# Kernel optimization log

Hardware: AMD Instinct MI355X
Metric: run time of the kernel (lower is better)

## Reference

```python
"""Hybrid bidirectional encoder trunk (Hymba-style parallel head groups).

Each layer: RMSNorm -> one combined input projection whose columns are split among
  A) chunked gMLP spatial gating (6 heads x 128 ch, 128-position chunks, full 128x128 W_s),
  B) FNet Fourier mixing (4 groups x 128 ch, Re of orthonormal 2-D DFT over (positions, group channels)),
  C) bidirectional S5 diagonal SSM (48 groups x 16 ch, 64 complex states per group, ZOH,
     associative scan each direction, Re(C h) + D u, then GELU + sigmoid GLU),
per-mixer output RMSNorm, concat -> one output projection -> residual; then RMSNorm -> SwiGLU FFN -> residual.
Final RMSNorm. Two request batches share all weights.
Inputs: x_prompt (BATCH, SEQ, D_MODEL), x_sample (DEC_BATCH, DEC_SEQ, D_MODEL).
Outputs: (y_prompt (BATCH, SEQ, D_MODEL), y_sample (DEC_BATCH, DEC_SEQ, D_MODEL)).
"""
import math
import jax, jax.numpy as jnp
from jax import lax

D_MODEL = 2048
BATCH = 4
SEQ = 4096
DEPTH = 2
DEC_BATCH = 2
DEC_SEQ = 4096

MIX_WIDTH = D_MODEL
A_HEADS = 6
A_HEAD_DIM = 128
A_WIDTH = A_HEADS * A_HEAD_DIM
CHUNK = 128
B_HEADS = 4
B_HEAD_DIM = 128
B_WIDTH = B_HEADS * B_HEAD_DIM
C_WIDTH = MIX_WIDTH - A_WIDTH - B_WIDTH
C_GROUP = 16
C_GROUPS = C_WIDTH // C_GROUP
C_STATE = 64
IN_WIDTH = 2 * A_WIDTH + B_WIDTH + C_WIDTH
D_FF = -(-8 * D_MODEL // (3 * 256)) * 256
EPS = 1e-6


def rms_norm(x, g):
    xf = x.astype(jnp.float32)
    y = xf * lax.rsqrt(jnp.mean(xf * xf, axis=-1, keepdims=True) + EPS)
    return (y * g.astype(jnp.float32)).astype(x.dtype)


def gmlp_mixer(z, v_gain, w_s, b_s):
    nb, s, _ = z.shape
    z = jax.nn.gelu(z)
    u, v = jnp.split(z, 2, axis=-1)
    v = rms_norm(v.reshape(nb, s, A_HEADS, A_HEAD_DIM), v_gain.reshape(A_HEADS, A_HEAD_DIM))
    vc = v.reshape(nb, s // CHUNK, CHUNK, A_HEADS, A_HEAD_DIM)
    mixed = jnp.einsum('hqk,bnkhd->bnqhd', w_s, vc) + b_s.T[None, None, :, :, None]
    return u * mixed.reshape(nb, s, A_WIDTH)


def fourier_mixer(z):
    nb, s, _ = z.shape
    zh = z.reshape(nb, s, B_HEADS, B_HEAD_DIM).astype(jnp.float32)
    f = jnp.fft.fft2(zh, axes=(1, 3), norm='ortho').real
    return f.reshape(nb, s, B_WIDTH).astype(z.dtype)


def _complex_diag_scan(a_re, a_im, x_re, x_im, reverse):
    def combine(e1, e2):
        a1r, a1i, x1r, x1i = e1
        a2r, a2i, x2r, x2i = e2
        return (a2r * a1r - a2i * a1i,
                a2r * a1i + a2i * a1r,
                a2r * x1r - a2i * x1i + x2r,
                a2r * x1i + a2i * x1r + x2i)
    ar = jnp.broadcast_to(a_re, x_re.shape)
    ai = jnp.broadcast_to(a_im, x_re.shape)
    _, _, hr, hi = lax.associative_scan(combine, (ar, ai, x_re, x_im), axis=1, reverse=reverse)
    return hr, hi


def s5_mixer(z, lam_re, lam_im, log_step, b_re, b_im, c_re, c_im, d_skip, w_glu, b_glu):
    nb, s, _ = z.shape
    f32 = jnp.float32
    u = z.reshape(nb, s, C_GROUPS, C_GROUP).astype(f32)
    lr = lam_re.astype(f32)
    li = lam_im.astype(f32)
    step = jnp.exp(log_step.astype(f32))[..., None]
    mag = jnp.exp(lr * step)
    ab_re = mag * jnp.cos(li * step)
    ab_im = mag * jnp.sin(li * step)
    den = lr * lr + li * li
    nr = ab_re - 1.0
    q_re = (nr * lr + ab_im * li) / den
    q_im = (ab_im * lr - nr * li) / den
    br = b_re.astype(f32)[None]
    bi = b_im.astype(f32)[None]
    bb_re = q_re[..., None] * br - q_im[..., None] * bi
    bb_im = q_re[..., None] * bi + q_im[..., None] * br
    h_re = 0.0
    h_im = 0.0
    for t, rev in ((0, False), (1, True)):
        xr = jnp.einsum('bsgc,gpc->bsgp', u, bb_re[t])
        xi = jnp.einsum('bsgc,gpc->bsgp', u, bb_im[t])
        hr, hi = _complex_diag_scan(ab_re[t], ab_im[t], xr, xi, rev)
        h_re = h_re + hr
        h_im = h_im + hi
    y = (jnp.einsum('bsgp,gcp->bsgc', h_re, c_re.astype(f32))
         - jnp.einsum('bsgp,gcp->bsgc', h_im, c_im.astype(f32))
         + d_skip.astype(f32).reshape(C_GROUPS, C_GROUP) * u)
    y = jax.nn.gelu(y.reshape(nb, s, C_WIDTH)).astype(z.dtype)
    return y * jax.nn.sigmoid(y @ w_glu + b_glu)


def trunk(x, p):
    for l in range(DEPTH):
        h = rms_norm(x, p['norm1_g'][l])
        zin = h @ p['w_in'][l]
        za = zin[..., :2 * A_WIDTH]
        zb = zin[..., 2 * A_WIDTH:2 * A_WIDTH + B_WIDTH]
        zc = zin[..., 2 * A_WIDTH + B_WIDTH:]
        ya = gmlp_mixer(za, p['a_v_g'][l], p['a_ws'][l], p['a_bs'][l])
        yb = fourier_mixer(zb)
        yc = s5_mixer(zc, p['c_lam_re'][l], p['c_lam_im'][l], p['c_log_step'][l],
                      p['c_b_re'][l], p['c_b_im'][l], p['c_c_re'][l], p['c_c_im'][l],
                      p['c_d'][l], p['c_w_glu'][l], p['c_b_glu'][l])
        og = p['out_norm_g'][l]
        y = jnp.concatenate([
            rms_norm(ya, og[:A_WIDTH]),
            rms_norm(yb, og[A_WIDTH:A_WIDTH + B_WIDTH]),
            rms_norm(yc, og[A_WIDTH + B_WIDTH:])], axis=-1)
        x = x + y @ p['w_out'][l]
        h = rms_norm(x, p['norm2_g'][l])
        x = x + (jax.nn.silu(h @ p['w_gate'][l]) * (h @ p['w_up'][l])) @ p['w_down'][l]
    return rms_norm(x, p['final_g'])


def setup_inputs(seed: int = 0) -> dict:
    key = jax.random.key(seed)
    k = jax.random.split(key, 24)
    f32 = jnp.float32
    nrm = lambda kk, shape, scale: jax.random.normal(kk, shape, f32) * scale
    n_idx = jnp.arange(C_STATE, dtype=f32)
    return {
        'x_prompt': nrm(k[0], (BATCH, SEQ, D_MODEL), 1.0),
        'x_sample': nrm(k[1], (DEC_BATCH, DEC_SEQ, D_MODEL), 1.0),
        'norm1_g': 1.0 + nrm(k[2], (DEPTH, D_MODEL), 0.02),
        'w_in': nrm(k[3], (DEPTH, D_MODEL, IN_WIDTH), D_MODEL ** -0.5),
        'a_v_g': 1.0 + nrm(k[4], (DEPTH, A_WIDTH), 0.02),
        'a_ws': nrm(k[5], (DEPTH, A_HEADS, CHUNK, CHUNK), 0.5 * CHUNK ** -0.5),
        'a_bs': 1.0 + nrm(k[6], (DEPTH, A_HEADS, CHUNK), 0.02),
        'c_lam_re': -0.5 + nrm(k[7], (DEPTH, 2, C_GROUPS, C_STATE), 0.01),
        'c_lam_im': math.pi * n_idx + nrm(k[8], (DEPTH, 2, C_GROUPS, C_STATE), 0.01),
        'c_log_step': jax.random.uniform(k[9], (DEPTH, 2, C_GROUPS), f32, math.log(1e-3), math.log(1e-1)),
        'c_b_re': nrm(k[10], (DEPTH, C_GROUPS, C_STATE, C_GROUP), (2 * C_GROUP) ** -0.5),
        'c_b_im': nrm(k[11], (DEPTH, C_GROUPS, C_STATE, C_GROUP), (2 * C_GROUP) ** -0.5),
        'c_c_re': nrm(k[12], (DEPTH, C_GROUPS, C_GROUP, C_STATE), C_STATE ** -0.5),
        'c_c_im': nrm(k[13], (DEPTH, C_GROUPS, C_GROUP, C_STATE), C_STATE ** -0.5),
        'c_d': nrm(k[14], (DEPTH, C_WIDTH), 1.0),
        'c_w_glu': nrm(k[15], (DEPTH, C_WIDTH, C_WIDTH), C_WIDTH ** -0.5),
        'c_b_glu': nrm(k[16], (DEPTH, C_WIDTH), 0.02),
        'out_norm_g': 1.0 + nrm(k[17], (DEPTH, MIX_WIDTH), 0.02),
        'w_out': nrm(k[18], (DEPTH, MIX_WIDTH, D_MODEL), MIX_WIDTH ** -0.5),
        'norm2_g': 1.0 + nrm(k[19], (DEPTH, D_MODEL), 0.02),
        'w_gate': nrm(k[20], (DEPTH, D_MODEL, D_FF), D_MODEL ** -0.5),
        'w_up': nrm(k[21], (DEPTH, D_MODEL, D_FF), D_MODEL ** -0.5),
        'w_down': nrm(k[22], (DEPTH, D_FF, D_MODEL), D_FF ** -0.5),
        'final_g': 1.0 + nrm(k[23], (D_MODEL,), 0.02),
    }


def reference(x_prompt, x_sample, norm1_g, w_in, a_v_g, a_ws, a_bs, c_lam_re, c_lam_im,
              c_log_step, c_b_re, c_b_im, c_c_re, c_c_im, c_d, c_w_glu, c_b_glu,
              out_norm_g, w_out, norm2_g, w_gate, w_up, w_down, final_g):
    p = dict(norm1_g=norm1_g, w_in=w_in, a_v_g=a_v_g, a_ws=a_ws, a_bs=a_bs,
             c_lam_re=c_lam_re, c_lam_im=c_lam_im, c_log_step=c_log_step,
             c_b_re=c_b_re, c_b_im=c_b_im, c_c_re=c_c_re, c_c_im=c_c_im, c_d=c_d,
             c_w_glu=c_w_glu, c_b_glu=c_b_glu, out_norm_g=out_norm_g, w_out=w_out,
             norm2_g=norm2_g, w_gate=w_gate, w_up=w_up, w_down=w_down, final_g=final_g)
    y_prompt = trunk(x_prompt, p)
    y_sample = trunk(x_sample, p)
    return (y_prompt, y_sample)
```

## Files before the change

### kernel.hip

```cpp
#include <hip/hip_runtime.h>
#include <hip/hip_cooperative_groups.h>
#include <cstdio>
#include <cstdint>
namespace cg = cooperative_groups;

#ifndef MK_ONE_LAUNCH
#define MK_ONE_LAUNCH 1
#endif

#define LAS __attribute__((address_space(3)))
typedef unsigned short bf16_t;
typedef short bf16x8 __attribute__((ext_vector_type(8)));
typedef float f32x4 __attribute__((ext_vector_type(4)));
typedef float f32x2 __attribute__((ext_vector_type(2)));
typedef unsigned u32x4 __attribute__((ext_vector_type(4)));
typedef unsigned u32x2 __attribute__((ext_vector_type(2)));

constexpr int T = 24576, DM = 2048, NBATCH = 6, SEQ = 4096, DFF = 5632, INW = 2816;
constexpr int NGRP = 48, NCHUNK = T / 32;
constexpr float EPS = 1e-6f;
constexpr int NTHREADS = 512;
constexpr int LDS_BYTES = 131072 + 1024;

constexpr size_t WS_WINAC = 0;
// ... 27 lines not shown
struct Args { const float* in[24]; float* out; unsigned char* ws; int ph_lo, ph_hi; };

__device__ __forceinline__ int tid_l() { int t = threadIdx.x; asm volatile("" : "+v"(t)); return t; }
__device__ __forceinline__ unsigned cvt_pk_bf16(float lo, float hi) { unsigned r; asm("v_cvt_pk_bf16_f32 %0, %1, %2" : "=v"(r) : "v"(lo), "v"(hi)); return r; }
__device__ __forceinline__ float bf_lo(unsigned w) { return __uint_as_float(w << 16); }
__device__ __forceinline__ float bf_hi(unsigned w) { return __uint_as_float(w & 0xffff0000u); }
__device__ __forceinline__ bf16_t f2bf(float f) { return (bf16_t)(cvt_pk_bf16(f, 0.f) & 0xffffu); }
__device__ __forceinline__ float sigmoid_f(float v) { return __builtin_amdgcn_rcpf(1.0f + __builtin_amdgcn_exp2f(-1.4426950409f * v)); }
__device__ __forceinline__ float gelu_tanh(float x) { const float z = x * (1.5957691216f + 0.0713548163f * x * x); return x * sigmoid_f(z); }
__device__ __forceinline__ float wave_sum(float v) {
#pragma unroll
    for (int o = 32; o >= 1; o >>= 1) v += __shfl_xor(v, o);
    return v;
}

namespace pg8 {
constexpr int BM = 256, BK = 64, HALF = 128, HTB = HALF * BK * 2, STAGE_BYTES = 8 * HTB, NXCD = 8, WGM = 8;
__device__ __forceinline__ int lds_byte(int r, int c) { const int st = (r >> 4) * 2 + (c >> 5), rr = r & 15, cc = c & 31, ob = rr * 64 + cc * 2; return st * 1024 + (ob ^ (((ob >> 9) & 1) << 5)); }
__device__ __forceinline__ void stage_rc(int b, int& R, int& C) { const int st = b / 1024, sb = b % 1024, swz = sb ^ (((sb >> 9) & 1) << 5); R = (st >> 1) * 16 + swz / 64; C = (st & 1) * 32 + (swz % 64) / 2; }
__device__ __forceinline__ int perm32(int rho) { const int n = rho >> 4, i = rho & 15; return 8 * (i >> 2) + 4 * n + (i & 3); }

struct Unit { const char* A; const char* B; int pm, pn, grp; };
struct Sched {
    const char* A; const char* B; long gsA, gsB; int lda, ldb, nM, nN, nG, G, c, bmap;
    __device__ __forceinline__ bool next(int i, Unit& u) const {
        const int nwg = nM * nN;
        const long L = (long)i * G + c; if (c < 0 || L >= (long)nwg * nG) return false;
        const int grp = (int)(L / nwg); int wgid = (int)(L - (long)grp * nwg);
        { const int q = nwg / NXCD, r = nwg % NXCD, xcd = wgid % NXCD, off = wgid / NXCD; wgid = (xcd < r ? xcd * (q + 1) : r * (q + 1) + (xcd - r) * q) + off; }
        const int nig = WGM * nN, gid = wgid / nig, fm = gid * WGM, gsz = (nM - fm) < WGM ? (nM - fm) : WGM;
        u.pm = fm + ((wgid % nig) % gsz); u.pn = (wgid % nig) / gsz; u.grp = grp;
        u.A = A + (size_t)grp * gsA + (size_t)u.pm * 512 * lda; u.B = B + (size_t)grp * gsB + (bmap ? (size_t)((u.pn >> 4) * 4096 + (u.pn & 15) * 16) * 2 * ldb : (size_t)u.pn * 512 * ldb);
        return true;
    }
};

template <class Epi>
__device__ __forceinline__ void gemm_phase(LAS unsigned char* lds, const Sched& S, const int K, const Epi& E) {
    int tid = threadIdx.x; asm volatile("" : "+v"(tid));
    const int wid = __builtin_amdgcn_readfirstlane(tid >> 6), lane = tid & 63, wr = wid >> 2, wc = wid & 3, fr = lane & 15, fq = lane >> 4;
    const int nt = K / BK;
    unsigned voffA[2], voffB[2];
#pragma unroll
    for (int i = 0; i < 2; ++i) { int R, C; stage_rc(tid * 16 + i * 8192, R, C); const int Rb = Epi::PERM ? ((R & ~31) + perm32(R & 31)) : R;
        const int RbT = Epi::BMAP ? ((Rb >> 4) + 256 * (Rb & 15)) : Rb;
        voffA[i] = (unsigned)(R * S.lda + C) * 2u; voffB[i] = (unsigned)(RbT * S.ldb + C) * 2u; }
    const size_t kstep = (size_t)(BK * 2);
    const size_t hstepA = (size_t)HALF * S.lda * 2, hstepB = (size_t)(Epi::BMAP ? 8 : HALF) * S.ldb * 2;
    const unsigned ldsw = (unsigned)wid * 1024u;
    const int aoff = lds_byte(wr * 64 + fr, fq * 8), boff = lds_byte(wc * 32 + fr, fq * 8);
#define PG8_SA(b, h) (((b) * 2 + (h)) * HTB)
#define PG8_SB(b, h) ((4 + (b) * 2 + (h)) * HTB)
#define PG8_STAGE(bufoff, gbase, voff) do { _Pragma("unroll") for (int _i = 0; _i < 2; ++_i) \
// ... 130 lines not shown
#pragma unroll
                    for (int n = 0; n < 2; ++n) *(f32x4*)(rowp + bj * 128 + n * 16) = acc[ai][bj][m][n]; }
    } };
struct EpiYc { static constexpr bool PERM = true; static constexpr int BMAP = 0; bf16_t* ycpre;
    __device__ __forceinline__ void operator()(AccRef acc, const Unit& u, int wr, int wc, int fr, int fq) const {
        const int row0 = u.pm * 256 + wr * 64 + fr, col0 = u.pn * 256 + wc * 32 + 8 * fq;
#pragma unroll
        for (int ai = 0; ai < 2; ++ai)
#pragma unroll
            for (int m = 0; m < 4; ++m) { const int n = row0 + ai * 128 + m * 16;
#pragma unroll
                for (int bj = 0; bj < 2; ++bj) { const int col = col0 + bj * 128, i = col >> 4, c0 = col & 15;
                    *(u32x4*)(ycpre + ((size_t)(n * 32 + i) * 768 + u.grp * 16 + c0)) = pack8(gelu4(acc[ai][bj][m][0]), gelu4(acc[ai][bj][m][1])); } }
    } };
struct EpiGlu { static constexpr bool PERM = true; static constexpr int BMAP = 0; const bf16_t* ycpre; const float* bias; bf16_t* y;
    __device__ __forceinline__ void operator()(AccRef acc, const Unit& u, int wr, int wc, int fr, int fq) const {
        const int row0 = u.pm * 256 + wr * 64 + fr, col0 = u.pn * 256 + wc * 32 + 8 * fq;
        f32x4 bv[2][2];
#pragma unroll
        for (int bj = 0; bj < 2; ++bj)
#pragma unroll
            for (int n = 0; n < 2; ++n) bv[bj][n] = *(const f32x4*)(bias + col0 + bj * 128 + 4 * n);
#pragma unroll
        for (int ai = 0; ai < 2; ++ai)
#pragma unroll
            for (int m = 0; m < 4; ++m) { const size_t t = (size_t)(row0 + ai * 128 + m * 16);
#pragma unroll
                for (int bj = 0; bj < 2; ++bj) { const int col = col0 + bj * 128;
                    const u32x4 yc = *(const u32x4*)(ycpre + t * 768 + col);
                    const f32x4 v0 = acc[ai][bj][m][0] + bv[bj][0], v1 = acc[ai][bj][m][1] + bv[bj][1];
                    const f32x4 o0 = (f32x4){bf_lo(yc.x) * sigmoid_f(v0[0]), bf_hi(yc.x) * sigmoid_f(v0[1]), bf_lo(yc.y) * sigmoid_f(v0[2]), bf_hi(yc.y) * sigmoid_f(v0[3])};
                    const f32x4 o1 = (f32x4){bf_lo(yc.z) * sigmoid_f(v1[0]), bf_hi(yc.z) * sigmoid_f(v1[1]), bf_lo(yc.w) * sigmoid_f(v1[2]), bf_hi(yc.w) * sigmoid_f(v1[3])};
                    *(u32x4*)(y + t * 2048 + 1280 + col) = pack8(o0, o1); } }
    } };
struct EpiRes { static constexpr bool PERM = false; static constexpr int BMAP = 0; float* x; const float* r0; const float* r1adj;
    __device__ __forceinline__ void operator()(AccRef acc, const Unit& u, int wr, int wc, int fr, int fq) const {
        const int row0 = u.pm * 256 + wr * 64 + fr, col0 = u.pn * 256 + wc * 32 + 4 * fq;
        const float* sb = u.pm < 64 ? r0 : r1adj;
#pragma unroll
        for (int ai = 0; ai < 2; ++ai) {
            const size_t off = (size_t)(row0 + ai * 128) * 2048 + col0;
            f32x4 ld[4][2][2];
#pragma unroll
            for (int m = 0; m < 4; ++m)
#pragma unroll
                for (int bj = 0; bj < 2; ++bj)
#pragma unroll
                    for (int n = 0; n < 2; ++n) ld[m][bj][n] = *(const f32x4*)(sb + off + (size_t)m * 16 * 2048 + bj * 128 + n * 16);
#pragma unroll
            for (int m = 0; m < 4; ++m)
#pragma unroll
                for (int bj = 0; bj < 2; ++bj)
#pragma unroll
                    for (int n = 0; n < 2; ++n) *(f32x4*)(x + off + (size_t)m * 16 * 2048 + bj * 128 + n * 16) = ld[m][bj][n] + acc[ai][bj][m][n];
            asm volatile("" ::: "memory"); }
    } };
// ... 140 lines not shown
        for (int c = 0; c < 16; ++c) { const double br = (double)a.in[10][((l * 48 + g) * 64 + p) * 16 + c], bi = (double)a.in[11][((l * 48 + g) * 64 + p) * 16 + c];
            bbr[(p * 16 + c) * 2] = (float)(qr * br - qi * bi); bbr[(p * 16 + c) * 2 + 1] = (float)(qr * bi + qi * br); }
    }
    for (int idx = tid; idx < 1024; idx += NTHREADS) { const int c = idx >> 6, p = idx & 63;
        ccx[idx * 2] = a.in[12][((l * 48 + g) * 16 + c) * 64 + p]; ccx[idx * 2 + 1] = a.in[13][((l * 48 + g) * 16 + c) * 64 + p]; }
    __syncthreads();
    for (int idx = tid; idx < 8192; idx += NTHREADS) { const int t = idx >> 10, cp = idx & 1023, p = idx & 63;
        const float Cr = ccx[cp * 2], Ci = ccx[cp * 2 + 1], wr_ = ap8[(t * 64 + p) * 2], wi_ = ap8[(t * 64 + p) * 2 + 1];
        cw[idx * 2] = Cr * wr_ - Ci * wi_; cw[idx * 2 + 1] = Cr * wi_ + Ci * wr_; }
    __syncthreads();
#pragma unroll
    for (int k = 0; k < 4; ++k) { const int o = tid + k * NTHREADS, t = o >> 8, c = (o >> 4) & 15, c2 = o & 15;
        float s = 0.f;
        for (int p = 0; p < 64; ++p) s += cw[((t * 16 + c) * 64 + p) * 2] * bbr[(p * 16 + c2) * 2] - cw[((t * 16 + c) * 64 + p) * 2 + 1] * bbr[(p * 16 + c2) * 2 + 1];
        KTp[((size_t)((g * 2 + dir) * 32 + tb * 8 + t)) * 256 + c * 16 + c2] = s; }
    __syncthreads();
}
__device__ __forceinline__ void s5_te(const Args& a, int l, int task) {
    const int tid = tid_l(), g = task >> 2, qd = task & 3, r = tid >> 2, sub = tid & 3, i = qd * 8 + (r >> 4), c = r & 15;
    const float* KTp = (const float*)(a.ws + WS_KT); const float* APWp = (const float*)(a.ws + WS_APW);
    bf16_t* rowp = (bf16_t*)(a.ws + WS_TE) + ((size_t)g * 512 + i * 16 + c) * 768;
    const float dsk = a.in[14][l * 768 + g * 16 + c];
    const float* kf = KTp + (size_t)((g * 2 + 0) * 32) * 256 + c * 16; const float* kb = KTp + (size_t)((g * 2 + 1) * 32) * 256 + c * 16;
#pragma unroll 2
    for (int jj = 0; jj < 8; ++jj) { const int j = sub * 8 + jj;
        f32x4 v[4];
        if (j < i) {
#pragma unroll
            for (int q = 0; q < 4; ++q) v[q] = *(const f32x4*)(kf + (i - j) * 256 + q * 4);
        } else if (j > i) {
#pragma unroll
            for (int q = 0; q < 4; ++q) v[q] = *(const f32x4*)(kb + (j - i) * 256 + q * 4);
        } else {
#pragma unroll
            for (int q = 0; q < 4; ++q) { v[q] = *(const f32x4*)(kf + q * 4) + *(const f32x4*)(kb + q * 4);
#pragma unroll
                for (int e = 0; e < 4; ++e) v[q][e] += (q * 4 + e == c) ? dsk : 0.f; }
        }
        *(u32x4*)(rowp + j * 16) = pack8(v[0], v[1]); *(u32x4*)(rowp + j * 16 + 8) = pack8(v[2], v[3]); }
    { const int dir = sub >> 1, p0 = (sub & 1) * 32, e = dir == 0 ? i + 1 : 32 - i;
      const float* cr = a.in[12] + ((l * 48 + g) * 16 + c) * 64 + p0; const float* ci = a.in[13] + ((l * 48 + g) * 16 + c) * 64 + p0;
      const float* aw = APWp + ((size_t)((g * 2 + dir) * 33 + e) * 64 + p0) * 2;
#pragma unroll 2
      for (int p4 = 0; p4 < 32; p4 += 4) { const f32x4 Cr = *(const f32x4*)(cr + p4), Ci = *(const f32x4*)(ci + p4), w0 = *(const f32x4*)(aw + p4 * 2), w1 = *(const f32x4*)(aw + p4 * 2 + 4);
          u32x4 ww; ww.x = cvt_pk_bf16(Cr[0] * w0[0] - Ci[0] * w0[1], -(Cr[0] * w0[1] + Ci[0] * w0[0])); ww.y = cvt_pk_bf16(Cr[1] * w0[2] - Ci[1] * w0[3], -(Cr[1] * w0[3] + Ci[1] * w0[2]));
          ww.z = cvt_pk_bf16(Cr[2] * w1[0] - Ci[2] * w1[1], -(Cr[2] * w1[1] + Ci[2] * w1[0])); ww.w = cvt_pk_bf16(Cr[3] * w1[2] - Ci[3] * w1[3], -(Cr[3] * w1[3] + Ci[3] * w1[2]));
          *(u32x4*)(rowp + 512 + dir * 128 + (p0 + p4) * 2) = ww; } }
}

__device__ __forceinline__ void winbf_task(LAS unsigned char* lds, const float* w_in_l, bf16_t* dst, int task) {
    const int tid = tid_l(), g = task & 3, k0 = (task >> 2) * 64;
    LAS float* Wt = (LAS float*)lds;
    LAS float* tc = Wt + 64 * 128; LAS float* ts = tc + 128;
    { const int k = tid >> 3, c16 = (tid & 7) * 16; const float* s = w_in_l + (size_t)(k0 + k) * INW + 1536 + g * 128 + c16;
#pragma unroll
      for (int q = 0; q < 4; ++q) *(LAS f32x4*)(Wt + k * 128 + c16 + q * 4) = *(const f32x4*)(s + q * 4); }
    if (tid < 128) { float sn, cs; sincospif((float)tid * (1.0f / 64.0f), &sn, &cs); tc[tid] = cs; ts[tid] = sn; }
    __syncthreads();
    const int cp = tid & 127, kq = tid >> 7;
    float aC[16], aS[16];
#pragma unroll
    for (int kk = 0; kk < 16; ++kk) { aC[kk] = 0.f; aS[kk] = 0.f; }
    for (int c = 0; c < 128; ++c) { const int idx = (c * cp) & 127; const float vc = tc[idx], vs = ts[idx];
#pragma unroll
        for (int kk = 0; kk < 16; ++kk) { const float w = Wt[(kq * 16 + kk) * 128 + c]; aC[kk] += w * vc; aS[kk] += w * vs; } }
    bf16_t* dc = dst + (size_t)(g * 128 + cp) * 2048 + k0 + kq * 16; bf16_t* ds = dst + (size_t)(512 + g * 128 + cp) * 2048 + k0 + kq * 16;
    u32x4 w; w.x = cvt_pk_bf16(aC[0], aC[1]); w.y = cvt_pk_bf16(aC[2], aC[3]); w.z = cvt_pk_bf16(aC[4], aC[5]); w.w = cvt_pk_bf16(aC[6], aC[7]); *(u32x4*)dc = w;
    w.x = cvt_pk_bf16(aC[8], aC[9]); w.y = cvt_pk_bf16(aC[10], aC[11]); w.z = cvt_pk_bf16(aC[12], aC[13]); w.w = cvt_pk_bf16(aC[14], aC[15]); *(u32x4*)(dc + 8) = w;
    w.x = cvt_pk_bf16(aS[0], aS[1]); w.y = cvt_pk_bf16(aS[2], aS[3]); w.z = cvt_pk_bf16(aS[4], aS[5]); w.w = cvt_pk_bf16(aS[6], aS[7]); *(u32x4*)ds = w;
    w.x = cvt_pk_bf16(aS[8], aS[9]); w.y = cvt_pk_bf16(aS[10], aS[11]); w.z = cvt_pk_bf16(aS[12], aS[13]); w.w = cvt_pk_bf16(aS[14], aS[15]); *(u32x4*)(ds + 8) = w;
    __syncthreads();
}

__device__ __forceinline__ void d256_gen(bf16_t* d256, int bx, int G) {
    for (int idx = bx * NTHREADS + tid_l(); idx < 256 * 512; idx += G * NTHREADS) { const int k1 = idx >> 9, ri = (idx >> 8) & 1, n1 = idx & 255, e = (n1 * k1) & 255;
        float sn, cs; sincospif((float)e * (1.0f / 128.0f), &sn, &cs);
        d256[idx] = f2bf((ri == 0 ? cs : -sn) * 0.0013810679320049757f); }
}
__device__ __forceinline__ void fft16_pass(LAS unsigned char* lds, const bf16_t* zf2, bf16_t* vt, int bx, int G) {
    const int tid = tid_l();
    LAS float* tw = (LAS float*)lds;
    for (int i = tid; i < 4096; i += NTHREADS) { float sn, cs; sincospif((float)i * (1.0f / 2048.0f), &sn, &cs); tw[2 * i] = cs; tw[2 * i + 1] = sn; }
    __syncthreads();
    const int n1 = tid & 255, sub = tid >> 8;
    for (int task = bx * 2 + sub; task < 3072; task += G * 2) {
        const bf16_t* src = zf2 + ((size_t)task * 256 + n1) * 32;
        const u32x4 w0 = *(const u32x4*)src, w1 = *(const u32x4*)(src + 8), w2 = *(const u32x4*)(src + 16), w3 = *(const u32x4*)(src + 24);
        float zr[16], zi[16];
#pragma unroll
        for (int e = 0; e < 4; ++e) { zr[2 * e] = bf_lo(w0[e]); zr[2 * e + 1] = bf_hi(w0[e]); zr[8 + 2 * e] = bf_lo(w1[e]); zr[8 + 2 * e + 1] = bf_hi(w1[e]);
                                      zi[2 * e] = bf_lo(w2[e]); zi[2 * e + 1] = bf_hi(w2[e]); zi[8 + 2 * e] = bf_lo(w3[e]); zi[8 + 2 * e + 1] = bf_hi(w3[e]); }
        float Ar[4][4], Ai[4][4];
#pragma unroll
        for (int q = 0; q < 4; ++q) {
            const float s0r = zr[q] + zr[8 + q], s0i = zi[q] + zi[8 + q], s1r = zr[q] - zr[8 + q], s1i = zi[q] - zi[8 + q];
            const float s2r = zr[4 + q] + zr[12 + q], s2i = zi[4 + q] + zi[12 + q], s3r = zr[4 + q] - zr[12 + q], s3i = zi[4 + q] - zi[12 + q];
            Ar[q][0] = s0r + s2r; Ai[q][0] = s0i + s2i; Ar[q][2] = s0r - s2r; Ai[q][2] = s0i - s2i;
            Ar[q][1] = s1r - s3i; Ai[q][1] = s1i + s3r; Ar[q][3] = s1r + s3i; Ai[q][3] = s1i - s3r; }
        const float c1 = 0.9238795325f, s1 = 0.3826834324f, c2 = 0.7071067812f;
#define CMUL(xr, xi, cr, ci) { const float t_ = xr * (cr) - xi * (ci); xi = xr * (ci) + xi * (cr); xr = t_; }
        CMUL(Ar[1][1], Ai[1][1], c1, s1) CMUL(Ar[1][2], Ai[1][2], c2, c2) CMUL(Ar[1][3], Ai[1][3], s1, c1)
        CMUL(Ar[2][1], Ai[2][1], c2, c2) CMUL(Ar[2][2], Ai[2][2], 0.f, 1.f) CMUL(Ar[2][3], Ai[2][3], -c2, c2)
        CMUL(Ar[3][1], Ai[3][1], s1, c1) CMUL(Ar[3][2], Ai[3][2], -c2, c2) CMUL(Ar[3][3], Ai[3][3], -c1, -s1)
#undef CMUL
        float xr[16], xi[16];
#pragma unroll
        for (int r = 0; r < 4; ++r) {
            const float s0r = Ar[0][r] + Ar[2][r], s0i = Ai[0][r] + Ai[2][r], s1r = Ar[0][r] - Ar[2][r], s1i = Ai[0][r] - Ai[2][r];
            const float s2r = Ar[1][r] + Ar[3][r], s2i = Ai[1][r] + Ai[3][r], s3r = Ar[1][r] - Ar[3][r], s3i = Ai[1][r] - Ai[3][r];
            xr[r] = s0r + s2r; xi[r] = s0i + s2i; xr[r + 8] = s0r - s2r; xi[r + 8] = s0i - s2i;
            xr[r + 4] = s1r - s3i; xi[r + 4] = s1i + s3r; xr[r + 12] = s1r + s3i; xi[r + 12] = s1i - s3r; }
        const int b = task >> 9, gc = task & 511;
        bf16_t* dst = vt + ((size_t)(b * 16) * 512 + gc) * 512 + n1;
#pragma unroll
        for (int k2 = 0; k2 < 16; ++k2) { const int idx = (n1 * k2) & 4095; const float c = tw[2 * idx], sn = tw[2 * idx + 1];
            dst[(size_t)k2 * 512 * 512] = f2bf(xr[k2] * c - xi[k2] * sn); dst[(size_t)k2 * 512 * 512 + 256] = f2bf(xr[k2] * sn + xi[k2] * c); }
    }
    __syncthreads();
}

template <int MODE>
__device__ __forceinline__ void rms_rows(const float* xp, const float* xs, float* xres, const float* gain, bf16_t* outb, int bx, int G) {
    const int tid = tid_l(), lane = tid & 63, wave = tid >> 6;
    f32x4 gv[8];
#pragma unroll
    for (int it = 0; it < 8; ++it) gv[it] = *(const f32x4*)(gain + it * 256 + lane * 4);
    for (int row = bx * 8 + wave; row < T; row += G * 8) {
        const float* src = MODE == 0 ? (row < 16384 ? xp + (size_t)row * 2048 : xs + (size_t)(row - 16384) * 2048) : xres + (size_t)row * 2048;
        f32x4 v[8]; float ss = 0.f;
#pragma unroll
        for (int it = 0; it < 8; ++it) { v[it] = *(const f32x4*)(src + it * 256 + lane * 4); ss += v[it][0] * v[it][0] + v[it][1] * v[it][1] + v[it][2] * v[it][2] + v[it][3] * v[it][3]; }
        ss = wave_sum(ss);
        const float r = 1.0f / sqrtf(ss * (1.0f / 2048.0f) + EPS);
#pragma unroll
        for (int it = 0; it < 8; ++it) {
            const f32x4 o = v[it] * r * gv[it];
            if (MODE == 2) *(f32x4*)(xres + (size_t)row * 2048 + it * 256 + lane * 4) = o;
            else { u32x2 w; w.x = cvt_pk_bf16(o[0], o[1]); w.y = cvt_pk_bf16(o[2], o[3]); *(u32x2*)(outb + (size_t)row * 2048 + it * 256 + lane * 4) = w; }
        }
    }
}

__device__ __forceinline__ void outnorm_rows(bf16_t* y, const float* og, int bx, int G) {
    const int tid = tid_l(), lane = tid & 63, wave = tid >> 6;
    for (int row = (bx * 8 + wave) * 2; row < T; row += G * 16) {
        u32x4 w[2][4]; float ss[2][3];
#pragma unroll
        for (int rr = 0; rr < 2; ++rr)
#pragma unroll
            for (int it = 0; it < 4; ++it) w[rr][it] = *(const u32x4*)(y + (size_t)(row + rr) * 2048 + (it * 64 + lane) * 8);
#pragma unroll
        for (int rr = 0; rr < 2; ++rr) { ss[rr][0] = 0.f; ss[rr][1] = 0.f; ss[rr][2] = 0.f;
#pragma unroll
            for (int it = 0; it < 4; ++it) { const int ch = it * 64 + lane; float s = 0.f;
#pragma unroll
                for (int q = 0; q < 4; ++q) { const float a0 = bf_lo(w[rr][it][q]), a1 = bf_hi(w[rr][it][q]); s += a0 * a0 + a1 * a1; }
                const int seg = ch < 96 ? 0 : (ch < 160 ? 1 : 2);
                ss[rr][0] += seg == 0 ? s : 0.f; ss[rr][1] += seg == 1 ? s : 0.f; ss[rr][2] += seg == 2 ? s : 0.f; }
            ss[rr][0] = wave_sum(ss[rr][0]); ss[rr][1] = wave_sum(ss[rr][1]); ss[rr][2] = wave_sum(ss[rr][2]); }
#pragma unroll
        for (int rr = 0; rr < 2; ++rr) {
            const float r0 = 1.0f / sqrtf(ss[rr][0] * (1.0f / 768.0f) + EPS), r1 = 1.0f / sqrtf(ss[rr][1] * (1.0f / 512.0f) + EPS), r2 = 1.0f / sqrtf(ss[rr][2] * (1.0f / 768.0f) + EPS);
// ... 24 lines not shown
      for (int q = 0; q < 4; ++q)
#pragma unroll
          for (int e = 0; e < 4; ++e) { const int d = dq + q * 8 + e * 2;
              vT[d * 136 + k] = f2bf(bf_lo(w[q][e]) * r * vg[h * 128 + d]); vT[(d + 1) * 136 + k] = f2bf(bf_hi(w[q][e]) * r * vg[h * 128 + d + 1]); } }
    __syncthreads();
    const int q0 = (wid >> 1) * 32, d0 = (wid & 1) * 64;
    f32x4 acc[2][4];
#pragma unroll
    for (int mq = 0; mq < 2; ++mq)
#pragma unroll
        for (int nd = 0; nd < 4; ++nd) acc[mq][nd] = (f32x4){0.f, 0.f, 0.f, 0.f};
#pragma unroll
    for (int ks = 0; ks < 4; ++ks) {
        bf16x8 af[2], bfr[4];
#pragma unroll
        for (int mq = 0; mq < 2; ++mq) af[mq] = *(const bf16x8*)(wsb + (size_t)(h * 128 + q0 + mq * 16 + fr) * 128 + ks * 32 + fq * 8);
#pragma unroll
        for (int nd = 0; nd < 4; ++nd) bfr[nd] = *(const LAS bf16x8*)(vT + (d0 + nd * 16 + fr) * 136 + ks * 32 + fq * 8);
#pragma unroll
        for (int mq = 0; mq < 2; ++mq)
#pragma unroll
            for (int nd = 0; nd < 4; ++nd) acc[mq][nd] = __builtin_amdgcn_mfma_f32_16x16x32_bf16(bfr[nd], af[mq], acc[mq][nd], 0, 0, 0);
    }
#pragma unroll
    for (int mq = 0; mq < 2; ++mq) { const int q = q0 + mq * 16 + fr; const float b = bs[h * 128 + q];
#pragma unroll
        for (int nd = 0; nd < 4; ++nd) { const int d = d0 + nd * 16 + 4 * fq;
            const u32x2 uu = *(const u32x2*)(zina + (size_t)(t0 + q) * 1536 + h * 128 + d);
            const f32x4 m = acc[mq][nd] + b;
            u32x2 o; o.x = cvt_pk_bf16(bf_lo(uu.x) * m[0], bf_hi(uu.x) * m[1]); o.y = cvt_pk_bf16(bf_lo(uu.y) * m[2], bf_hi(uu.y) * m[3]);
            *(u32x2*)(y + (size_t)(t0 + q) * 2048 + h * 128 + d) = o; } }
    __syncthreads();
}

__device__ __forceinline__ void carry_scan(const float* xs, const float* ALp, bf16_t* ucat, int bx) {
    const int idx = bx * NTHREADS + tid_l();
    if (idx >= 48 * 6 * 128) return;
    const int p = idx & 63, dir = (idx >> 6) & 1, b = (idx >> 7) % 6, g = idx / 768;
    const f32x2 aL = *(const f32x2*)(ALp + ((g * 2 + dir) * 64 + p) * 2);
    float hr = 0.f, hi = 0.f;
#pragma unroll 32
    for (int s = 0; s < 128; ++s) { const int c = dir == 0 ? s : 127 - s; const size_t chunk = (size_t)g * 768 + b * 128 + c;
        const f32x2 x = *(const f32x2*)(xs + chunk * 256 + dir * 128 + p * 2);
        *(unsigned*)(ucat + chunk * 768 + 512 + dir * 128 + p * 2) = cvt_pk_bf16(hr, hi);
        const float nr = aL.x * hr - aL.y * hi + x.x, ni = aL.x * hi + aL.y * hr + x.y; hr = nr; hi = ni; }
}

__device__ __forceinline__ void grid_bar(unsigned* cnt, unsigned target) {
    asm volatile("s_waitcnt vmcnt(0)" ::: "memory");
    __syncthreads();
    if (threadIdx.x == 0) {
// ... 51 lines not shown
        PH_BEGIN(0)
            for (int g = bx; g < NGRP; g += G) s5_group_a(lds, a, l, g);
            for (int t = G - 1 - bx; t < NGRP * 8; t += G) s5_ktab(lds, a, l, t);
            for (int t = (bx + G - 48) % G; t < 128; t += G) winbf_task(lds, a.in[3] + (size_t)l * 2048 * INW, WINBF, t);
            if (l == 0) d256_gen(D256, bx, G);
            {
                const float* s = a.in[5] + (size_t)l * 6 * 128 * 128;
                for (int i = bx * NTHREADS + tid_l(); i < 6 * 128 * 128 / 2; i += G * NTHREADS) ((unsigned*)WSB)[i] = cvt_pk_bf16(s[2 * i], s[2 * i + 1]);
            }
            {
                const TrDesc td[4] = {
                    {a.in[3] + (size_t)l * 2048 * INW, INW, 2048, 0, 1536, WINAC, 0, 0},
                    {a.in[3] + (size_t)l * 2048 * INW, INW, 2048, 2048, 768, WINAC, 0, 1536},
                    {a.in[18] + (size_t)l * 2048 * 2048, 2048, 2048, 0, 2048, WOUT, 0, 0},
                    {a.in[15] + (size_t)l * 768 * 768, 768, 768, 0, 768, WGLU, 0, 0}};
                const int ntile[4] = {32 * 6, 32 * 3, 32 * 8, 12 * 3};
#pragma unroll
                for (int m = 0; m < 4; ++m) transpose_run<SelOne>(lds, td[m], bx, ntile[m], G);
            }
            if (l == 0) rms_rows<0>(a.in[0], a.in[1], X, a.in[2], SLOT1, bx, G);
            else        rms_rows<1>(nullptr, nullptr, X, a.in[2] + l * 2048, SLOT1, bx, G);
        PH_END
        PH_BEGIN(1)
            { pg8::Sched S{(const char*)SLOT1, (const char*)WINAC, 0, 0, 2048, 2048, T / 256, 9, 1, G, bx, 0}; EpiWin E{ZINA, UCAT}; pg8::gemm_phase(lds, S, 2048, E); }
            { pg8::Sched S{(const char*)WINBF, (const char*)SLOT1, 0, 0, 2048, 2048, 4, T / 256, 1, G, G - 1 - bx, 1}; EpiZft2 E{ZFT}; pg8::gemm_phase(lds, S, 2048, E); }
        PH_END
        PH_BEGIN(2)
            fft16_pass(lds, ZFT, VT, bx, G);
            { pg8::Sched S{(const char*)UCAT, (const char*)GM, (long)768 * 768 * 2, (long)256 * 512 * 2, 768, 512, 3, 1, NGRP, G, bx, 0}; EpiXs E{XS}; pg8::gemm_phase(lds, S, 512, E); }
            for (int t = G - 1 - bx; t < 192 * 6; t += G) gmlp_task(lds, ZINA, WSB, a.in[4] + l * 768, a.in[6] + l * 768, SLOT1, t);
            for (int t = bx; t < NGRP * 4; t += G) s5_te(a, l, t);
        PH_END
        PH_BEGIN(3)
            if (bx < 72) carry_scan(XS, AL, UCAT, bx);
            else { pg8::Sched S{(const char*)D256, (const char*)VT, 0, 0, 512, 512, 1, 192, 1, G - 72, bx - 72, 0}; EpiFour2 E{SLOT1}; pg8::gemm_phase(lds, S, 512, E); }
        PH_END
        PH_BEGIN(4)
            { pg8::Sched S{(const char*)UCAT, (const char*)TE, (long)768 * 768 * 2, (long)512 * 768 * 2, 768, 768, 3, 2, NGRP, G, bx, 0}; EpiYc E{YCPRE}; pg8::gemm_phase(lds, S, 768, E); }
            FFN_CONVERT(0, 1056);
        PH_END
        PH_BEGIN(5)
            { pg8::Sched S{(const char*)YCPRE, (const char*)WGLU, 0, 0, 768, 768, T / 256, 3, 1, G, bx, 0}; EpiGlu E{YCPRE, a.in[16] + l * 768, SLOT1}; pg8::gemm_phase(lds, S, 768, E); }
            FFN_CONVERT(1056, 2112);
        PH_END
        PH_BEGIN(6)
            outnorm_rows(SLOT1, a.in[17] + l * 2048, bx, G);
        PH_END
        PH_BEGIN(7)
            { pg8::Sched S{(const char*)SLOT1, (const char*)WOUT, 0, 0, 2048, 2048, T / 256, 8, 1, G, bx, 0}; EpiRes E{X, l == 0 ? a.in[0] : X, (l == 0 ? a.in[1] : X + (size_t)16384 * 2048) - (size_t)16384 * 2048}; pg8::gemm_phase(lds, S, 2048, E); }
        PH_END
        PH_BEGIN(8)
            rms_rows<1>(nullptr, nullptr, X, a.in[19] + l * 2048, SLOT1, bx, G);
        PH_END
        PH_BEGIN(9)
            { pg8::Sched S{(const char*)SLOT1, (const char*)WGU, 0, 0, 2048, 2048, T / 256, 44, 1, G, bx, 0}; EpiSwi E{HID}; pg8::gemm_phase(lds, S, 2048, E); }
        PH_END
        PH_BEGIN(10)
            { pg8::Sched S{(const char*)HID, (const char*)WDOWN, 0, 0, DFF, DFF, T / 256, 8, 1, G, bx, 0}; EpiRes E{X, X, X}; pg8::gemm_phase(lds, S, DFF, E); }
        PH_END
    }
    PH_BEGIN(11)
        rms_rows<2>(nullptr, nullptr, X, a.in[23], nullptr, bx, G);
    PH_END
#undef PH_BEGIN
#undef PH_END
}

extern "C" void kernel_launch(void* const* d_in, const int* in_sizes, int n_in, void* d_out, int out_size, void* d_ws, size_t ws_size, hipStream_t stream) {
    static int grid = 0;
    if (grid == 0) {
        if (n_in != 24 || out_size != T * DM || ws_size < WS_END) { fprintf(stderr, "kernel_launch: unexpected shapes / workspace (n_in %d out %d ws %zu need %zu)\n", n_in, out_size, ws_size, (size_t)WS_END); grid = -1; return; }
        int dev = 0, cus = 0, per_cu = 0;
        if (hipGetDevice(&dev) != hipSuccess || hipDeviceGetAttribute(&cus, hipDeviceAttributeMultiprocessorCount, dev) != hipSuccess) { grid = -1; return; }
        if (hipFuncSetAttribute((const void*)mega_fwd, hipFuncAttributeMaxDynamicSharedMemorySize, LDS_BYTES) != hipSuccess) { fprintf(stderr, "kernel_launch: hipFuncSetAttribute failed\n"); grid = -1; return; }
        if (hipOccupancyMaxActiveBlocksPerMultiprocessor(&per_cu, (const void*)mega_fwd, NTHREADS, LDS_BYTES) != hipSuccess || per_cu < 1) { fprintf(stderr, "kernel_launch: occupancy query says %d\n", per_cu); per_cu = 1; }
        (void)hipGetLastError();
        grid = cus * 1;
    }
    if (grid < 0) return;
    if (hipMemsetAsync((char*)d_ws + WS_CTL, 0, 256, stream) != hipSuccess) { fprintf(stderr, "kernel_launch: memset of the barrier word failed\n"); return; }
    Args a{};
// ... 15 lines not shown
```

Measured before the change: 5.199 ms.

## Batch epilogue loads, prefetch FFT inputs, tune GEMM group width, overlap phase-3 work

Several independent tweaks. GEMM schedules get a per-call group-M swizzle width, set to 4 for the out-projection and FFN GEMMs. The GLU, gMLP and S5 kernel epilogues now issue their global loads in batches before use, and the fft16 pass software-prefetches the next task's input. rms_rows processes two rows per wave for more memory-level parallelism. Phase 3 now lets blocks 64-71 run the Fourier GEMM after their carry_scan, so that work is shared. The gains depend on latency hiding and L2 reuse, and the extra live values raise register pressure.

```diff
diff --git a/kernel.hip b/kernel.hip
--- a/kernel.hip
+++ b/kernel.hip
@@ -73,13 +73,13 @@
 
 struct Unit { const char* A; const char* B; int pm, pn, grp; };
 struct Sched {
-    const char* A; const char* B; long gsA, gsB; int lda, ldb, nM, nN, nG, G, c, bmap;
+    const char* A; const char* B; long gsA, gsB; int lda, ldb, nM, nN, nG, G, c, bmap, wgm;
     __device__ __forceinline__ bool next(int i, Unit& u) const {
         const int nwg = nM * nN;
         const long L = (long)i * G + c; if (c < 0 || L >= (long)nwg * nG) return false;
         const int grp = (int)(L / nwg); int wgid = (int)(L - (long)grp * nwg);
         { const int q = nwg / NXCD, r = nwg % NXCD, xcd = wgid % NXCD, off = wgid / NXCD; wgid = (xcd < r ? xcd * (q + 1) : r * (q + 1) + (xcd - r) * q) + off; }
-        const int nig = WGM * nN, gid = wgid / nig, fm = gid * WGM, gsz = (nM - fm) < WGM ? (nM - fm) : WGM;
+        const int nig = wgm * nN, gid = wgid / nig, fm = gid * wgm, gsz = (nM - fm) < wgm ? (nM - fm) : wgm;
         u.pm = fm + ((wgid % nig) % gsz); u.pn = (wgid % nig) / gsz; u.grp = grp;
         u.A = A + (size_t)grp * gsA + (size_t)u.pm * 512 * lda; u.B = B + (size_t)grp * gsB + (bmap ? (size_t)((u.pn >> 4) * 4096 + (u.pn & 15) * 16) * 2 * ldb : (size_t)u.pn * 512 * ldb);
         return true;
@@ -256,16 +256,21 @@
 #pragma unroll
             for (int n = 0; n < 2; ++n) bv[bj][n] = *(const f32x4*)(bias + col0 + bj * 128 + 4 * n);
 #pragma unroll
-        for (int ai = 0; ai < 2; ++ai)
+        for (int ai = 0; ai < 2; ++ai) {
+            u32x4 yc[4][2];
+#pragma unroll
+            for (int m = 0; m < 4; ++m)
+#pragma unroll
+                for (int bj = 0; bj < 2; ++bj) yc[m][bj] = *(const u32x4*)(ycpre + (size_t)(row0 + ai * 128 + m * 16) * 768 + col0 + bj * 128);
 #pragma unroll
             for (int m = 0; m < 4; ++m) { const size_t t = (size_t)(row0 + ai * 128 + m * 16);
 #pragma unroll
-                for (int bj = 0; bj < 2; ++bj) { const int col = col0 + bj * 128;
-                    const u32x4 yc = *(const u32x4*)(ycpre + t * 768 + col);
+                for (int bj = 0; bj < 2; ++bj) { const int col = col0 + bj * 128; const u32x4 w = yc[m][bj];
                     const f32x4 v0 = acc[ai][bj][m][0] + bv[bj][0], v1 = acc[ai][bj][m][1] + bv[bj][1];
-                    const f32x4 o0 = (f32x4){bf_lo(yc.x) * sigmoid_f(v0[0]), bf_hi(yc.x) * sigmoid_f(v0[1]), bf_lo(yc.y) * sigmoid_f(v0[2]), bf_hi(yc.y) * sigmoid_f(v0[3])};
-                    const f32x4 o1 = (f32x4){bf_lo(yc.z) * sigmoid_f(v1[0]), bf_hi(yc.z) * sigmoid_f(v1[1]), bf_lo(yc.w) * sigmoid_f(v1[2]), bf_hi(yc.w) * sigmoid_f(v1[3])};
+                    const f32x4 o0 = (f32x4){bf_lo(w.x) * sigmoid_f(v0[0]), bf_hi(w.x) * sigmoid_f(v0[1]), bf_lo(w.y) * sigmoid_f(v0[2]), bf_hi(w.y) * sigmoid_f(v0[3])};
+                    const f32x4 o1 = (f32x4){bf_lo(w.z) * sigmoid_f(v1[0]), bf_hi(w.z) * sigmoid_f(v1[1]), bf_lo(w.w) * sigmoid_f(v1[2]), bf_hi(w.w) * sigmoid_f(v1[3])};
                     *(u32x4*)(y + t * 2048 + 1280 + col) = pack8(o0, o1); } }
+            asm volatile("" ::: "memory"); }
     } };
 struct EpiRes { static constexpr bool PERM = false; static constexpr int BMAP = 0; float* x; const float* r0; const float* r1adj;
     __device__ __forceinline__ void operator()(AccRef acc, const Unit& u, int wr, int wc, int fr, int fq) const {
@@ -452,22 +457,22 @@
     bf16_t* rowp = (bf16_t*)(a.ws + WS_TE) + ((size_t)g * 512 + i * 16 + c) * 768;
     const float dsk = a.in[14][l * 768 + g * 16 + c];
     const float* kf = KTp + (size_t)((g * 2 + 0) * 32) * 256 + c * 16; const float* kb = KTp + (size_t)((g * 2 + 1) * 32) * 256 + c * 16;
-#pragma unroll 2
-    for (int jj = 0; jj < 8; ++jj) { const int j = sub * 8 + jj;
-        f32x4 v[4];
-        if (j < i) {
-#pragma unroll
-            for (int q = 0; q < 4; ++q) v[q] = *(const f32x4*)(kf + (i - j) * 256 + q * 4);
-        } else if (j > i) {
-#pragma unroll
-            for (int q = 0; q < 4; ++q) v[q] = *(const f32x4*)(kb + (j - i) * 256 + q * 4);
-        } else {
-#pragma unroll
-            for (int q = 0; q < 4; ++q) { v[q] = *(const f32x4*)(kf + q * 4) + *(const f32x4*)(kb + q * 4);
-#pragma unroll
-                for (int e = 0; e < 4; ++e) v[q][e] += (q * 4 + e == c) ? dsk : 0.f; }
-        }
-        *(u32x4*)(rowp + j * 16) = pack8(v[0], v[1]); *(u32x4*)(rowp + j * 16 + 8) = pack8(v[2], v[3]); }
+#pragma unroll
+    for (int jb = 0; jb < 8; jb += 4) {
+        f32x4 v[4][4];
+#pragma unroll
+        for (int jq = 0; jq < 4; ++jq) { const int j = sub * 8 + jb + jq;
+            const float* kp = j < i ? kf + (i - j) * 256 : (j > i ? kb + (j - i) * 256 : kf);
+#pragma unroll
+            for (int q = 0; q < 4; ++q) v[jq][q] = *(const f32x4*)(kp + q * 4);
+            if (j == i) {
+#pragma unroll
+                for (int q = 0; q < 4; ++q) { v[jq][q] += *(const f32x4*)(kb + q * 4);
+#pragma unroll
+                    for (int e = 0; e < 4; ++e) v[jq][q][e] += (q * 4 + e == c) ? dsk : 0.f; } } }
+#pragma unroll
+        for (int jq = 0; jq < 4; ++jq) { const int j = sub * 8 + jb + jq;
+            *(u32x4*)(rowp + j * 16) = pack8(v[jq][0], v[jq][1]); *(u32x4*)(rowp + j * 16 + 8) = pack8(v[jq][2], v[jq][3]); } }
     { const int dir = sub >> 1, p0 = (sub & 1) * 32, e = dir == 0 ? i + 1 : 32 - i;
       const float* cr = a.in[12] + ((l * 48 + g) * 16 + c) * 64 + p0; const float* ci = a.in[13] + ((l * 48 + g) * 16 + c) * 64 + p0;
       const float* aw = APWp + ((size_t)((g * 2 + dir) * 33 + e) * 64 + p0) * 2;
@@ -513,9 +518,11 @@
     for (int i = tid; i < 4096; i += NTHREADS) { float sn, cs; sincospif((float)i * (1.0f / 2048.0f), &sn, &cs); tw[2 * i] = cs; tw[2 * i + 1] = sn; }
     __syncthreads();
     const int n1 = tid & 255, sub = tid >> 8;
+    u32x4 pw0, pw1, pw2, pw3;
+    { const int task0 = bx * 2 + sub; if (task0 < 3072) { const bf16_t* src = zf2 + ((size_t)task0 * 256 + n1) * 32; pw0 = *(const u32x4*)src; pw1 = *(const u32x4*)(src + 8); pw2 = *(const u32x4*)(src + 16); pw3 = *(const u32x4*)(src + 24); } }
     for (int task = bx * 2 + sub; task < 3072; task += G * 2) {
-        const bf16_t* src = zf2 + ((size_t)task * 256 + n1) * 32;
-        const u32x4 w0 = *(const u32x4*)src, w1 = *(const u32x4*)(src + 8), w2 = *(const u32x4*)(src + 16), w3 = *(const u32x4*)(src + 24);
+        const u32x4 w0 = pw0, w1 = pw1, w2 = pw2, w3 = pw3;
+        if (task + G * 2 < 3072) { const bf16_t* src = zf2 + ((size_t)(task + G * 2) * 256 + n1) * 32; pw0 = *(const u32x4*)src; pw1 = *(const u32x4*)(src + 8); pw2 = *(const u32x4*)(src + 16); pw3 = *(const u32x4*)(src + 24); }
         float zr[16], zi[16];
 #pragma unroll
         for (int e = 0; e < 4; ++e) { zr[2 * e] = bf_lo(w0[e]); zr[2 * e + 1] = bf_hi(w0[e]); zr[8 + 2 * e] = bf_lo(w1[e]); zr[8 + 2 * e + 1] = bf_hi(w1[e]);
@@ -555,19 +562,26 @@
     f32x4 gv[8];
 #pragma unroll
     for (int it = 0; it < 8; ++it) gv[it] = *(const f32x4*)(gain + it * 256 + lane * 4);
-    for (int row = bx * 8 + wave; row < T; row += G * 8) {
-        const float* src = MODE == 0 ? (row < 16384 ? xp + (size_t)row * 2048 : xs + (size_t)(row - 16384) * 2048) : xres + (size_t)row * 2048;
-        f32x4 v[8]; float ss = 0.f;
-#pragma unroll
-        for (int it = 0; it < 8; ++it) { v[it] = *(const f32x4*)(src + it * 256 + lane * 4); ss += v[it][0] * v[it][0] + v[it][1] * v[it][1] + v[it][2] * v[it][2] + v[it][3] * v[it][3]; }
-        ss = wave_sum(ss);
-        const float r = 1.0f / sqrtf(ss * (1.0f / 2048.0f) + EPS);
-#pragma unroll
-        for (int it = 0; it < 8; ++it) {
-            const f32x4 o = v[it] * r * gv[it];
-            if (MODE == 2) *(f32x4*)(xres + (size_t)row * 2048 + it * 256 + lane * 4) = o;
-            else { u32x2 w; w.x = cvt_pk_bf16(o[0], o[1]); w.y = cvt_pk_bf16(o[2], o[3]); *(u32x2*)(outb + (size_t)row * 2048 + it * 256 + lane * 4) = w; }
-        }
+    for (int row = (bx * 8 + wave) * 2; row < T; row += G * 16) {
+        f32x4 v[2][8]; float ss[2] = {0.f, 0.f};
+#pragma unroll
+        for (int rr = 0; rr < 2; ++rr) { const int r_ = row + rr;
+            const float* src = MODE == 0 ? (r_ < 16384 ? xp + (size_t)r_ * 2048 : xs + (size_t)(r_ - 16384) * 2048) : xres + (size_t)r_ * 2048;
+#pragma unroll
+            for (int it = 0; it < 8; ++it) v[rr][it] = *(const f32x4*)(src + it * 256 + lane * 4); }
+#pragma unroll
+        for (int rr = 0; rr < 2; ++rr) {
+#pragma unroll
+            for (int it = 0; it < 8; ++it) ss[rr] += v[rr][it][0] * v[rr][it][0] + v[rr][it][1] * v[rr][it][1] + v[rr][it][2] * v[rr][it][2] + v[rr][it][3] * v[rr][it][3];
+            ss[rr] = wave_sum(ss[rr]); }
+#pragma unroll
+        for (int rr = 0; rr < 2; ++rr) { const float r = 1.0f / sqrtf(ss[rr] * (1.0f / 2048.0f) + EPS);
+#pragma unroll
+            for (int it = 0; it < 8; ++it) {
+                const f32x4 o = v[rr][it] * r * gv[it];
+                if (MODE == 2) *(f32x4*)(xres + (size_t)(row + rr) * 2048 + it * 256 + lane * 4) = o;
+                else { u32x2 w; w.x = cvt_pk_bf16(o[0], o[1]); w.y = cvt_pk_bf16(o[2], o[3]); *(u32x2*)(outb + (size_t)(row + rr) * 2048 + it * 256 + lane * 4) = w; }
+            } }
     }
 }
 
@@ -638,11 +652,16 @@
 #pragma unroll
             for (int nd = 0; nd < 4; ++nd) acc[mq][nd] = __builtin_amdgcn_mfma_f32_16x16x32_bf16(bfr[nd], af[mq], acc[mq][nd], 0, 0, 0);
     }
+    u32x2 uq[2][4];
+#pragma unroll
+    for (int mq = 0; mq < 2; ++mq)
+#pragma unroll
+        for (int nd = 0; nd < 4; ++nd) uq[mq][nd] = *(const u32x2*)(zina + (size_t)(t0 + q0 + mq * 16 + fr) * 1536 + h * 128 + d0 + nd * 16 + 4 * fq);
 #pragma unroll
     for (int mq = 0; mq < 2; ++mq) { const int q = q0 + mq * 16 + fr; const float b = bs[h * 128 + q];
 #pragma unroll
         for (int nd = 0; nd < 4; ++nd) { const int d = d0 + nd * 16 + 4 * fq;
-            const u32x2 uu = *(const u32x2*)(zina + (size_t)(t0 + q) * 1536 + h * 128 + d);
+            const u32x2 uu = uq[mq][nd];
             const f32x4 m = acc[mq][nd] + b;
             u32x2 o; o.x = cvt_pk_bf16(bf_lo(uu.x) * m[0], bf_hi(uu.x) * m[1]); o.y = cvt_pk_bf16(bf_lo(uu.y) * m[2], bf_hi(uu.y) * m[3]);
             *(u32x2*)(y + (size_t)(t0 + q) * 2048 + h * 128 + d) = o; } }
@@ -740,41 +759,41 @@
             else        rms_rows<1>(nullptr, nullptr, X, a.in[2] + l * 2048, SLOT1, bx, G);
         PH_END
         PH_BEGIN(1)
-            { pg8::Sched S{(const char*)SLOT1, (const char*)WINAC, 0, 0, 2048, 2048, T / 256, 9, 1, G, bx, 0}; EpiWin E{ZINA, UCAT}; pg8::gemm_phase(lds, S, 2048, E); }
-            { pg8::Sched S{(const char*)WINBF, (const char*)SLOT1, 0, 0, 2048, 2048, 4, T / 256, 1, G, G - 1 - bx, 1}; EpiZft2 E{ZFT}; pg8::gemm_phase(lds, S, 2048, E); }
+            { pg8::Sched S{(const char*)SLOT1, (const char*)WINAC, 0, 0, 2048, 2048, T / 256, 9, 1, G, bx, 0, 8}; EpiWin E{ZINA, UCAT}; pg8::gemm_phase(lds, S, 2048, E); }
+            { pg8::Sched S{(const char*)WINBF, (const char*)SLOT1, 0, 0, 2048, 2048, 4, T / 256, 1, G, G - 1 - bx, 1, 8}; EpiZft2 E{ZFT}; pg8::gemm_phase(lds, S, 2048, E); }
         PH_END
         PH_BEGIN(2)
             fft16_pass(lds, ZFT, VT, bx, G);
-            { pg8::Sched S{(const char*)UCAT, (const char*)GM, (long)768 * 768 * 2, (long)256 * 512 * 2, 768, 512, 3, 1, NGRP, G, bx, 0}; EpiXs E{XS}; pg8::gemm_phase(lds, S, 512, E); }
+            { pg8::Sched S{(const char*)UCAT, (const char*)GM, (long)768 * 768 * 2, (long)256 * 512 * 2, 768, 512, 3, 1, NGRP, G, bx, 0, 8}; EpiXs E{XS}; pg8::gemm_phase(lds, S, 512, E); }
             for (int t = G - 1 - bx; t < 192 * 6; t += G) gmlp_task(lds, ZINA, WSB, a.in[4] + l * 768, a.in[6] + l * 768, SLOT1, t);
             for (int t = bx; t < NGRP * 4; t += G) s5_te(a, l, t);
         PH_END
         PH_BEGIN(3)
             if (bx < 72) carry_scan(XS, AL, UCAT, bx);
-            else { pg8::Sched S{(const char*)D256, (const char*)VT, 0, 0, 512, 512, 1, 192, 1, G - 72, bx - 72, 0}; EpiFour2 E{SLOT1}; pg8::gemm_phase(lds, S, 512, E); }
+            if (bx >= 64) { pg8::Sched S{(const char*)D256, (const char*)VT, 0, 0, 512, 512, 1, 192, 1, G - 64, bx - 64, 0, 8}; EpiFour2 E{SLOT1}; pg8::gemm_phase(lds, S, 512, E); }
         PH_END
         PH_BEGIN(4)
-            { pg8::Sched S{(const char*)UCAT, (const char*)TE, (long)768 * 768 * 2, (long)512 * 768 * 2, 768, 768, 3, 2, NGRP, G, bx, 0}; EpiYc E{YCPRE}; pg8::gemm_phase(lds, S, 768, E); }
+            { pg8::Sched S{(const char*)UCAT, (const char*)TE, (long)768 * 768 * 2, (long)512 * 768 * 2, 768, 768, 3, 2, NGRP, G, bx, 0, 8}; EpiYc E{YCPRE}; pg8::gemm_phase(lds, S, 768, E); }
             FFN_CONVERT(0, 1056);
         PH_END
         PH_BEGIN(5)
-            { pg8::Sched S{(const char*)YCPRE, (const char*)WGLU, 0, 0, 768, 768, T / 256, 3, 1, G, bx, 0}; EpiGlu E{YCPRE, a.in[16] + l * 768, SLOT1}; pg8::gemm_phase(lds, S, 768, E); }
+            { pg8::Sched S{(const char*)YCPRE, (const char*)WGLU, 0, 0, 768, 768, T / 256, 3, 1, G, bx, 0, 8}; EpiGlu E{YCPRE, a.in[16] + l * 768, SLOT1}; pg8::gemm_phase(lds, S, 768, E); }
             FFN_CONVERT(1056, 2112);
         PH_END
         PH_BEGIN(6)
             outnorm_rows(SLOT1, a.in[17] + l * 2048, bx, G);
         PH_END
         PH_BEGIN(7)
-            { pg8::Sched S{(const char*)SLOT1, (const char*)WOUT, 0, 0, 2048, 2048, T / 256, 8, 1, G, bx, 0}; EpiRes E{X, l == 0 ? a.in[0] : X, (l == 0 ? a.in[1] : X + (size_t)16384 * 2048) - (size_t)16384 * 2048}; pg8::gemm_phase(lds, S, 2048, E); }
+            { pg8::Sched S{(const char*)SLOT1, (const char*)WOUT, 0, 0, 2048, 2048, T / 256, 8, 1, G, bx, 0, 4}; EpiRes E{X, l == 0 ? a.in[0] : X, (l == 0 ? a.in[1] : X + (size_t)16384 * 2048) - (size_t)16384 * 2048}; pg8::gemm_phase(lds, S, 2048, E); }
         PH_END
         PH_BEGIN(8)
             rms_rows<1>(nullptr, nullptr, X, a.in[19] + l * 2048, SLOT1, bx, G);
         PH_END
         PH_BEGIN(9)
-            { pg8::Sched S{(const char*)SLOT1, (const char*)WGU, 0, 0, 2048, 2048, T / 256, 44, 1, G, bx, 0}; EpiSwi E{HID}; pg8::gemm_phase(lds, S, 2048, E); }
+            { pg8::Sched S{(const char*)SLOT1, (const char*)WGU, 0, 0, 2048, 2048, T / 256, 44, 1, G, bx, 0, 4}; EpiSwi E{HID}; pg8::gemm_phase(lds, S, 2048, E); }
         PH_END
         PH_BEGIN(10)
-            { pg8::Sched S{(const char*)HID, (const char*)WDOWN, 0, 0, DFF, DFF, T / 256, 8, 1, G, bx, 0}; EpiRes E{X, X, X}; pg8::gemm_phase(lds, S, DFF, E); }
+            { pg8::Sched S{(const char*)HID, (const char*)WDOWN, 0, 0, DFF, DFF, T / 256, 8, 1, G, bx, 0, 4}; EpiRes E{X, X, X}; pg8::gemm_phase(lds, S, DFF, E); }
         PH_END
     }
     PH_BEGIN(11)
```

Result: no change. 5.151 ms (-0.9%).
